# Optimization experiments

Hardware: AMD Instinct MI355X
Metric: run time of the kernel (lower is better)

The kernel has to match this reference:

```python
"""Hybrid autoregressive decoder trunk (DEPTH identical layers).

Per layer:
  h = RMSNorm(x)
  one combined input projection of h, columns partitioned into
    [MLA q-latent | MLA kv-latent | MLA shared rope key | HGRN2 q | HGRN2 forget | HGRN2 input | HGRN2 output gate | gate_A | gate_B]
  branch A: multi-head latent attention (low-rank q and kv, decoupled rotary key), causal softmax attention
  branch B: HGRN2 gated linear recurrence with state expansion (chunkwise), grouped RMSNorm and swish output gate
  merged = sigmoid(gate_A) * P_A(A) + sigmoid(gate_B) * P_B(B);  x = x + W_o merged
  x = x + W_down( silu(g) * u ),  [g, u] = causal depthwise conv3( W_up RMSNorm(x) )
Final RMSNorm.

Inputs: x (BATCH, SEQ, D_MODEL) float32, positions (BATCH, SEQ) int32, per-layer weights stacked on a leading DEPTH axis.
Output: (BATCH, SEQ, D_MODEL).
"""
import jax, jax.numpy as jnp
from jax import lax
import numpy as np

D_MODEL = 2048
BATCH = 1
SEQ = 8192
DEPTH = 4

MLA_HEADS = D_MODEL // 128
Q_LORA = 512
KV_LORA = 512
NOPE_DIM = 128
ROPE_DIM = 64
V_DIM = 128
ROPE_THETA = 10000.0
Q_BLOCK = 128
MASK_VALUE = -1e30
HGRN_HEADS = D_MODEL // 128
HGRN_DK = 128
HGRN_DV = 128
HGRN_K = HGRN_HEADS * HGRN_DK
HGRN_V = HGRN_HEADS * HGRN_DV
CHUNK = 64
MIN_FORGET = 1e-30
D_FF = ((8 * D_MODEL // 3 + 255) // 256) * 256
CONV_WIDTH = 3
EPS = 1e-6
IN_SPLITS = (Q_LORA, KV_LORA, ROPE_DIM, HGRN_K, HGRN_K, HGRN_V, HGRN_V, D_MODEL, D_MODEL)
IN_WIDTH = sum(IN_SPLITS)


def rmsnorm(x, g):
    xf = x.astype(jnp.float32)
    y = xf * lax.rsqrt(jnp.mean(xf * xf, axis=-1, keepdims=True) + EPS)
    return (y * g.astype(jnp.float32)).astype(x.dtype)


def rope_tables(positions):
    inv_freq = ROPE_THETA ** (-jnp.arange(0, ROPE_DIM, 2, dtype=jnp.float32) / ROPE_DIM)
    ang = positions.astype(jnp.float32)[..., None] * inv_freq
    return jnp.cos(ang)[:, :, None, :], jnp.sin(ang)[:, :, None, :]


def apply_rope(x, cos, sin):
    xf = x.astype(jnp.float32)
    x1, x2 = jnp.split(xf, 2, axis=-1)
    return jnp.concatenate([x1 * cos - x2 * sin, x2 * cos + x1 * sin], axis=-1).astype(x.dtype)


def causal_block_attention(q, k, v):
    B, S, H, Dqk = q.shape
    nb = S // Q_BLOCK
    scale = Dqk ** -0.5
    qb = q.reshape(B, nb, Q_BLOCK, H, Dqk).transpose(1, 0, 2, 3, 4)
    key_pos = jnp.arange(S)

    def one_block(args):
        q_blk, blk = args
        s = jnp.einsum('bqhd,bkhd->bhqk', q_blk, k).astype(jnp.float32) * scale
        q_pos = blk * Q_BLOCK + jnp.arange(Q_BLOCK)
        s = jnp.where(key_pos[None, :] <= q_pos[:, None], s, MASK_VALUE)
        p = jax.nn.softmax(s, axis=-1).astype(v.dtype)
        return jnp.einsum('bhqk,bkhd->bqhd', p, v)

    out = lax.map(one_block, (qb, jnp.arange(nb)))
    return out.transpose(1, 0, 2, 3, 4).reshape(B, S, H, v.shape[-1])


def hgrn2_chunkwise(q, k, log_f, v):
    B, S, H, DK = q.shape
    DV = v.shape[-1]
    nc = S // CHUNK

    def to_chunks(t):
        return t.astype(jnp.float32).reshape(B, nc, CHUNK, H, t.shape[-1]).transpose(1, 0, 3, 2, 4)

    qc, kc, gc, vc = to_chunks(q), to_chunks(k), to_chunks(log_f), to_chunks(v)
    causal = jnp.tril(jnp.ones((CHUNK, CHUNK), dtype=bool))[:, :, None]

    def step(state, inp):
        q_, k_, g_, v_ = inp
        b = jnp.cumsum(g_, axis=-2)
        diff = b[..., :, None, :] - b[..., None, :, :]
        decay = jnp.where(causal, jnp.exp(jnp.where(causal, diff, 0.0)), 0.0)
        scores = jnp.einsum('bhtd,bhsd,bhtsd->bhts', q_, k_, decay)
        o_intra = jnp.einsum('bhts,bhsv->bhtv', scores, v_)
        o_inter = jnp.einsum('bhtd,bhdv->bhtv', q_ * jnp.exp(b), state)
        b_last = b[..., -1:, :]
        k_dec = k_ * jnp.exp(b_last - b)
        new_state = state * jnp.exp(b_last[..., 0, :])[..., None] + jnp.einsum('bhsd,bhsv->bhdv', k_dec, v_)
        return new_state, o_intra + o_inter

    state0 = jnp.zeros((B, H, DK, DV), jnp.float32)
    _, out = lax.scan(step, state0, (qc, kc, gc, vc))
    return out.transpose(1, 0, 3, 2, 4).reshape(B, S, H, DV)


def causal_dwconv(u, w, b):
    S = u.shape[1]
    up = jnp.pad(u, ((0, 0), (CONV_WIDTH - 1, 0), (0, 0)))
    y = b
    for j in range(CONV_WIDTH):
        y = y + w[j] * up[:, j:j + S, :]
    return y


def setup_inputs(seed: int = 0) -> dict:
    key = jax.random.key(seed)
    ks = jax.random.split(key, 24)
    f32 = jnp.float32

    def nrm(k, shape, scale):
        return jax.random.normal(k, shape, f32) * scale

    def gain(k, shape):
        return 1.0 + 0.02 * jax.random.normal(k, shape, f32)

    res_scale = (2.0 * DEPTH) ** -0.5
    x = jax.random.normal(ks[0], (BATCH, SEQ, D_MODEL), f32)
    offsets = jax.random.randint(ks[1], (BATCH, 1), 0, 4096, dtype=jnp.int32)
    positions = offsets + jnp.arange(SEQ, dtype=jnp.int32)[None, :]
    return {
        "x": x,
        "positions": positions,
        "attn_norm_g": gain(ks[2], (DEPTH, D_MODEL)),
        "w_in": nrm(ks[3], (DEPTH, D_MODEL, IN_WIDTH), D_MODEL ** -0.5),
        "q_norm_g": gain(ks[4], (DEPTH, Q_LORA)),
        "w_uq": nrm(ks[5], (DEPTH, Q_LORA, MLA_HEADS * (NOPE_DIM + ROPE_DIM)), Q_LORA ** -0.5),
        "kv_norm_g": gain(ks[6], (DEPTH, KV_LORA)),
        "w_ukv": nrm(ks[7], (DEPTH, KV_LORA, MLA_HEADS * (NOPE_DIM + V_DIM)), KV_LORA ** -0.5),
        "hgrn_lb_logits": nrm(ks[8], (DEPTH, HGRN_K), 0.5),
        "hgrn_out_norm_g": gain(ks[9], (DEPTH, HGRN_DV)),
        "w_branch_a": nrm(ks[10], (DEPTH, MLA_HEADS * V_DIM, D_MODEL), (MLA_HEADS * V_DIM) ** -0.5),
        "w_branch_b": nrm(ks[11], (DEPTH, HGRN_V, D_MODEL), HGRN_V ** -0.5),
        "w_out": nrm(ks[12], (DEPTH, D_MODEL, D_MODEL), D_MODEL ** -0.5 * res_scale),
        "ffn_norm_g": gain(ks[13], (DEPTH, D_MODEL)),
        "w_up": nrm(ks[14], (DEPTH, D_MODEL, 2 * D_FF), D_MODEL ** -0.5),
        "conv_w": nrm(ks[15], (DEPTH, CONV_WIDTH, 2 * D_FF), CONV_WIDTH ** -0.5),
        "conv_b": nrm(ks[16], (DEPTH, 2 * D_FF), 0.01),
        "w_down": nrm(ks[17], (DEPTH, D_FF, D_MODEL), D_FF ** -0.5 * res_scale),
        "final_norm_g": gain(ks[18], (D_MODEL,)),
    }


def reference(x, positions, attn_norm_g, w_in, q_norm_g, w_uq, kv_norm_g, w_ukv, hgrn_lb_logits,
              hgrn_out_norm_g, w_branch_a, w_branch_b, w_out, ffn_norm_g, w_up, conv_w, conv_b,
              w_down, final_norm_g):
    B, S, _ = x.shape
    cos, sin = rope_tables(positions)
    p = jax.nn.softmax(hgrn_lb_logits.astype(jnp.float32), axis=0)
    lower_bounds = jnp.cumsum(p, axis=0) - p[0]
    split_points = [int(s) for s in np.cumsum(IN_SPLITS)[:-1]]

    for l in range(DEPTH):
        h = rmsnorm(x, attn_norm_g[l])
        proj = h @ w_in[l]
        c_q, c_kv, k_rope, hq, hf, hi, hg, gate_a, gate_b = jnp.split(proj, split_points, axis=-1)

        q = (rmsnorm(c_q, q_norm_g[l]) @ w_uq[l]).reshape(B, S, MLA_HEADS, NOPE_DIM + ROPE_DIM)
        kv = (rmsnorm(c_kv, kv_norm_g[l]) @ w_ukv[l]).reshape(B, S, MLA_HEADS, NOPE_DIM + V_DIM)
        q_nope, q_pe = q[..., :NOPE_DIM], q[..., NOPE_DIM:]
        k_nope, v = kv[..., :NOPE_DIM], kv[..., NOPE_DIM:]
        q_pe = apply_rope(q_pe, cos, sin)
        k_pe = jnp.broadcast_to(apply_rope(k_rope[:, :, None, :], cos, sin), (B, S, MLA_HEADS, ROPE_DIM))
        attn = causal_block_attention(jnp.concatenate([q_nope, q_pe], axis=-1),
                                      jnp.concatenate([k_nope, k_pe], axis=-1), v)
        attn = attn.reshape(B, S, MLA_HEADS * V_DIM)

        lb = lower_bounds[l]
        z = hf.astype(jnp.float32)
        forget = lb + (1.0 - lb) * jax.nn.sigmoid(z)
        log_f = jnp.log(jnp.maximum(forget, MIN_FORGET))
        k_in = 1.0 - forget
        rec = hgrn2_chunkwise(jax.nn.silu(hq).reshape(B, S, HGRN_HEADS, HGRN_DK),
                              k_in.reshape(B, S, HGRN_HEADS, HGRN_DK),
                              log_f.reshape(B, S, HGRN_HEADS, HGRN_DK),
                              hi.reshape(B, S, HGRN_HEADS, HGRN_DV)).astype(x.dtype)
        rec = rmsnorm(rec, hgrn_out_norm_g[l]) * jax.nn.silu(hg.reshape(B, S, HGRN_HEADS, HGRN_DV))
        rec = rec.reshape(B, S, HGRN_V)

        merged = (jax.nn.sigmoid(gate_a) * (attn @ w_branch_a[l])
                  + jax.nn.sigmoid(gate_b) * (rec @ w_branch_b[l]))
        x = x + merged @ w_out[l]

        h = rmsnorm(x, ffn_norm_g[l])
        u = causal_dwconv(h @ w_up[l], conv_w[l], conv_b[l])
        g, up = jnp.split(u, 2, axis=-1)
        x = x + (jax.nn.silu(g) * up) @ w_down[l]

    return rmsnorm(x, final_norm_g)
```

## Files before the change

### kernel.hip

```cpp
#include <hip/hip_runtime.h>
#include <cstdio>
#include <cstdint>
namespace pg8 {
#define PG8_LAS __attribute__((address_space(3)))
typedef unsigned short bf16_t;
typedef short bf16x8 __attribute__((ext_vector_type(8)));
typedef float f32x4 __attribute__((ext_vector_type(4)));
typedef unsigned u32x4 __attribute__((ext_vector_type(4)));
constexpr int BM = 256, BK = 64, HALF = 128, HTB = HALF * BK * 2  , STAGE_BYTES = 8 * HTB, NXCD = 8, WGM = 8;

__host__ __device__ __forceinline__ int lds_byte(int r, int c) { const int st = (r >> 4) * 2 + (c >> 5), rr = r & 15, cc = c & 31, ob = rr * 64 + cc * 2; return st * 1024 + (ob ^ (((ob >> 9) & 1) << 5)); }
__host__ __device__ __forceinline__ void stage_rc(int b, int& R, int& C) { const int st = b / 1024, sb = b % 1024, swz = sb ^ (((sb >> 9) & 1) << 5); R = (st >> 1) * 16 + swz / 64; C = (st & 1) * 32 + (swz % 64) / 2; }
__host__ __device__ __forceinline__ int perm32(int rho) { const int n = rho >> 4, i = rho & 15; return 8 * (i >> 2) + 4 * n + (i & 3); }

struct Unit { int pm, pn; };
struct Gemm { const bf16_t* A; const bf16_t* Bt; int M, N, K, lda, ldb; };

struct StaticOrder {
    int nM, nN, nwg, G, c;
    __host__ __device__ void init(int M, int N, int G_, int c_) { nM = M / BM; nN = N / BM; nwg = nM * nN; G = G_; c = c_; }
    __host__ __device__ bool next(int i, Unit& u) const {
        const long L = (long)i * G + c; if (L >= nwg) return false;
        int wgid = (int)L; { const int q = nwg / NXCD, r = nwg % NXCD, xcd = wgid % NXCD, off = wgid / NXCD; wgid = (xcd < r ? xcd * (q + 1) : r * (q + 1) + (xcd - r) * q) + off; }
        const int nig = WGM * nN, gid = wgid / nig, fm = gid * WGM, gsz = (nM - fm) < WGM ? (nM - fm) : WGM;
        u.pm = fm + ((wgid % nig) % gsz); u.pn = (wgid % nig) / gsz; return true;
    }
    __device__ __forceinline__ void a_ready(const Unit&) const {}
    __device__ __forceinline__ void done(const Unit&) const {}
};

__device__ __forceinline__ unsigned cvt_pk_bf16(float lo, float hi) { unsigned r; asm volatile("v_cvt_pk_bf16_f32 %0, %1, %2" : "=v"(r) : "v"(lo), "v"(hi)); return r; }
template <class Epi, class Sched, bool ALIGN_EPI = false, bool SP2 = false>
__device__ __forceinline__ void gemm_phase(PG8_LAS unsigned char* lds, const Gemm g, const Sched& S, const Epi& E) {
    int tid = threadIdx.x; asm volatile("" : "+v"(tid));
    const int wid = __builtin_amdgcn_readfirstlane(tid >> 6), lane = tid & 63, wr = wid >> 2, wc = wid & 3, fr = lane & 15, fq = lane >> 4;
    const int K = g.K, nt = K / BK;
    unsigned voffA[2], voffB[2];
#pragma unroll
    for (int i = 0; i < 2; ++i) { int R, C; stage_rc(tid * 16 + i * 8192, R, C); const int Rb = Epi::PERM ? ((R & ~31) + perm32(R & 31)) : R;
        voffA[i] = (unsigned)(R * g.lda + C) * 2u; voffB[i] = (unsigned)(Rb * g.ldb + C) * 2u; }
    const size_t kstep = (size_t)(BK * 2);
    const size_t hstepA = (size_t)HALF * g.lda * 2, hstepB = (size_t)HALF * g.ldb * 2;
    const size_t tstepA = 2 * hstepA, tstepB = 2 * hstepB;
    const unsigned ldsw = (unsigned)wid * 1024u;
    const int aoff = lds_byte(wr * 64 + fr, fq * 8), boff = lds_byte(wc * 32 + fr, fq * 8);
#define PG8_SA(b, h) (((b) * 2 + (h)) * HTB)
#define PG8_SB(b, h) ((4 + (b) * 2 + (h)) * HTB)
#define PG8_STAGE(bufoff, gbase, voff) do { _Pragma("unroll") for (int _i = 0; _i < 2; ++_i) \
        __builtin_amdgcn_global_load_lds((const unsigned*)((const char*)(gbase) + (voff)[_i]), (PG8_LAS unsigned*)(lds + (bufoff) + ldsw + _i * 8192), 16, 0, 0); } while (0)
#define PG8_LDA(dst, b, h) do { _Pragma("unroll") for (int m = 0; m < 4; ++m) _Pragma("unroll") for (int k = 0; k < 2; ++k) dst[m][k] = *(const PG8_LAS bf16x8*)(lds + PG8_SA(b, h) + aoff + m * 2048 + k * 1024); } while (0)
#define PG8_LDB(dst, b, h) do { _Pragma("unroll") for (int n = 0; n < 2; ++n) _Pragma("unroll") for (int k = 0; k < 2; ++k) dst[n][k] = *(const PG8_LAS bf16x8*)(lds + PG8_SB(b, h) + boff + n * 2048 + k * 1024); } while (0)
#define PG8_MMA(ai, bj, At, Bt) do { __builtin_amdgcn_s_setprio(1); _Pragma("unroll") for (int m = 0; m < 4; ++m) _Pragma("unroll") for (int n = 0; n < 2; ++n) _Pragma("unroll") for (int k = 0; k < 2; ++k) \
        acc[ai][bj][m][n] = __builtin_amdgcn_mfma_f32_16x16x32_bf16(Bt[n][k], At[m][k], acc[ai][bj][m][n], 0, 0, 0); __builtin_amdgcn_s_setprio(0); } while (0)
#define PG8_WAIT_V(n) asm volatile("s_waitcnt vmcnt(" #n ")" ::: "memory")
#define PG8_WAIT_L(n) asm volatile("s_waitcnt lgkmcnt(" #n ")" ::: "memory")
#define PG8_BAR __builtin_amdgcn_s_barrier()
#define PG8_SCHED __builtin_amdgcn_sched_barrier(0)
    Unit cur, nxt; int ui = 0;
    if (!S.next(0, cur)) return;
    f32x4 acc[2][2][4][2];
#pragma unroll
    for (int a = 0; a < 2; ++a)
#pragma unroll
        for (int b = 0; b < 2; ++b)
#pragma unroll
            for (int m = 0; m < 4; ++m)
#pragma unroll
                for (int n = 0; n < 2; ++n) acc[a][b][m][n] = (f32x4){0.f, 0.f, 0.f, 0.f};
    bf16x8 At[4][2], B0[2][2], B1[2][2];
    const char* cA = (const char*)g.A + (size_t)cur.pm * tstepA; const char* cB = (const char*)g.Bt + (size_t)cur.pn * tstepB;
    S.a_ready(cur);
    if constexpr (SP2) {
        PG8_STAGE(PG8_SB(0, 0), cB, voffB); PG8_STAGE(PG8_SB(0, 1), cB + hstepB, voffB); PG8_STAGE(PG8_SA(0, 0), cA, voffA); PG8_STAGE(PG8_SA(0, 1), cA + hstepA, voffA);
        if (wr == 1) PG8_BAR;
        PG8_WAIT_V(2); PG8_BAR;
        PG8_STAGE(PG8_SB(1, 0), cB + kstep, voffB); PG8_STAGE(PG8_SA(1, 0), cA + kstep, voffA); PG8_STAGE(PG8_SB(1, 1), cB + hstepB + kstep, voffB);
        PG8_WAIT_V(6); PG8_BAR;
    } else {
        PG8_STAGE(PG8_SB(0, 0), cB, voffB); PG8_STAGE(PG8_SA(0, 0), cA, voffA); PG8_STAGE(PG8_SB(0, 1), cB + hstepB, voffB); PG8_STAGE(PG8_SA(0, 1), cA + hstepA, voffA);
        if (wr == 1) PG8_BAR;
        PG8_WAIT_V(4); PG8_BAR;
        PG8_STAGE(PG8_SB(1, 0), cB + kstep, voffB); PG8_STAGE(PG8_SA(1, 0), cA + kstep, voffA); PG8_STAGE(PG8_SB(1, 1), cB + hstepB + kstep, voffB);
        PG8_WAIT_V(6); PG8_BAR;
    }
    for (;;) {
        const bool has_next = S.next(ui + 1, nxt);
        const char* nA = has_next ? (const char*)g.A + (size_t)nxt.pm * tstepA : cA; const char* nB = has_next ? (const char*)g.Bt + (size_t)nxt.pn * tstepB : cB;
        for (int t = 0; t < nt; t += 2) {
            const bool last = (t == nt - 2);
            const char* a1 = cA + (size_t)(t + 1) * kstep;
            const char* a2 = last ? nA : cA + (size_t)(t + 2) * kstep; const char* b2 = last ? nB : cB + (size_t)(t + 2) * kstep;
            const char* a3 = a2 + kstep; const char* b3 = b2 + kstep;
            if (last && has_next) S.a_ready(nxt);
            if constexpr (SP2) {
            PG8_LDB(B0, 0, 0); PG8_LDB(B1, 0, 1); PG8_SCHED; PG8_LDA(At, 0, 0); PG8_STAGE(PG8_SA(1, 1), a1 + hstepA, voffA);
            PG8_WAIT_V(8); PG8_WAIT_L(0); PG8_BAR; PG8_MMA(0, 0, At, B0); PG8_MMA(0, 1, At, B1); PG8_BAR; PG8_SCHED;
// ... 19 lines not shown
            PG8_LDA(At, 1, 1); PG8_STAGE(PG8_SA(1, 0), a3, voffA);
            PG8_BAR; PG8_WAIT_L(0); PG8_MMA(1, 0, At, B0); PG8_BAR; PG8_SCHED;
            PG8_STAGE(PG8_SB(1, 1), b3 + hstepB, voffB);
            PG8_WAIT_V(6); PG8_BAR; PG8_MMA(1, 1, At, B1); PG8_BAR;
            }
        }
        if constexpr (ALIGN_EPI) { if (wr == 0) PG8_BAR; }
        if constexpr (!Epi::AFTER_DRAIN) { E(acc, cur, wr, wc, fr, fq); S.done(cur); }
        if (!has_next) break;
#pragma unroll
        for (int a = 0; a < 2; ++a)
#pragma unroll
            for (int b = 0; b < 2; ++b)
#pragma unroll
                for (int m = 0; m < 4; ++m)
#pragma unroll
                    for (int n = 0; n < 2; ++n) acc[a][b][m][n] = (f32x4){0.f, 0.f, 0.f, 0.f};
        cur = nxt; cA = nA; cB = nB; ++ui;
        if constexpr (ALIGN_EPI) { if (wr == 1) PG8_BAR; }
    }
    PG8_WAIT_V(0);
    if constexpr (!ALIGN_EPI) { if (wr == 0) PG8_BAR; }
    PG8_BAR;
    if constexpr (Epi::AFTER_DRAIN) { E.fused(acc, cur, wr, wc, fr, fq, lds, wid, lane); S.done(cur); }
#undef PG8_SA
#undef PG8_SB
#undef PG8_STAGE
#undef PG8_LDA
#undef PG8_LDB
#undef PG8_MMA
#undef PG8_WAIT_V
#undef PG8_WAIT_L
#undef PG8_BAR
#undef PG8_SCHED
}
}

constexpr int S_ = 8192, DM = 2048, DEPTH = 4, NH = 16;
constexpr int QL = 512, KVL = 512, ROPE = 64, NOPE = 128, VD = 128;
constexpr int INW = 13376;
constexpr int DFF = 5632, DFF2 = 11264;
constexpr int NNAT = 11520;
constexpr int WINR = NNAT + 2048;
constexpr float EPS = 1e-6f;
constexpr float LOG2E = 1.4426950408889634f;
constexpr float QSCALE = 0.07216878364870323f * 1.4426950408889634f;
constexpr int NWAVES = 8, NTHR = 512;

constexpr size_t MiB = 1u << 20;
constexpr size_t WS_CTL = 0, CTL_ZERO_BYTES = 1 * MiB;
constexpr size_t WS_COS = 1 * MiB, WS_SIN = 2 * MiB, WS_LB = 3 * MiB, WS_SSQ = 4 * MiB;
constexpr size_t WS_W = 5 * MiB;
constexpr size_t LW_IN = 0, LW_UQ = 53 * MiB, LW_K = 56 * MiB, LW_V = 58 * MiB, LW_A = 60 * MiB, LW_B = 68 * MiB, LW_O = 76 * MiB, LW_UP = 84 * MiB, LW_DN = 128 * MiB, LW = 150 * MiB;
constexpr size_t WS_XN = WS_W + 4 * LW;
constexpr size_t WS_MIX = WS_XN + 32 * MiB;
constexpr size_t WS_CQKV = WS_MIX;
constexpr size_t WS_KPE = WS_CQKV + 16 * MiB;
constexpr size_t WS_HQ = WS_KPE + 1 * MiB;
constexpr size_t GSTRIDE = 32 * MiB;
constexpr size_t WS_HG = WS_HQ + GSTRIDE, WS_GA = WS_HQ + 2 * GSTRIDE, WS_GB = WS_HQ + 3 * GSTRIDE;
constexpr size_t WS_HF = WS_HQ + 4 * GSTRIDE;
constexpr size_t WS_VTH = WS_HF + 64 * MiB;
constexpr size_t WS_QN = WS_VTH + 32 * MiB;
constexpr size_t WS_QR = WS_QN + 32 * MiB;
constexpr size_t WS_KN = WS_QR + 16 * MiB;
constexpr size_t WS_VT = WS_KN + 32 * MiB;
constexpr size_t WS_ATT = WS_VT + 32 * MiB;
constexpr size_t WS_REC = WS_ATT + 32 * MiB;
constexpr size_t WS_RRAW = WS_REC + 32 * MiB;
constexpr size_t WS_HU = WS_RRAW + 64 * MiB;
constexpr size_t WS_HS = WS_HU + 128 * MiB;
constexpr size_t WS_M1 = WS_HS + 64 * MiB;
constexpr size_t WS_MRG = WS_M1 + 64 * MiB;
constexpr size_t WS_MIX_END = WS_MRG + 32 * MiB;
constexpr size_t WS_U = WS_MIX;
constexpr size_t WS_ACT = WS_U + 176 * MiB;
static_assert(WS_ACT + 88 * MiB <= WS_MIX_END, "FFN overlay fits the mixer region");
constexpr size_t WS_END = WS_MIX_END;
constexpr int CW_BAR = 4096;

constexpr int RING_OFF = 0, RING_BYTES = 131072;
constexpr int LDSCTL_OFF = RING_BYTES, MISC_OFF = LDSCTL_OFF + 320;
constexpr int LDS_BYTES = 147456;

#define GAS __attribute__((address_space(1)))
#define LAS __attribute__((address_space(3)))
typedef unsigned short bf16;
typedef unsigned v4u __attribute__((ext_vector_type(4)));
typedef unsigned v2u __attribute__((ext_vector_type(2)));
typedef float f32x4 __attribute__((ext_vector_type(4)));
typedef float f32x2 __attribute__((ext_vector_type(2)));
typedef short bf16x8 __attribute__((ext_vector_type(8)));
typedef GAS unsigned gu32;
#define LDS_WAIT() asm volatile("s_waitcnt lgkmcnt(0)" ::: "memory")
#define VM_WAIT() asm volatile("s_waitcnt vmcnt(0)" ::: "memory")
__device__ __forceinline__ unsigned f2bf(float f) { unsigned u = __builtin_bit_cast(unsigned, f); return (u + 0x7fffu + ((u >> 16) & 1u)) >> 16; }
__device__ __forceinline__ unsigned pk2(float lo, float hi) { return f2bf(lo) | (f2bf(hi) << 16); }
__device__ __forceinline__ float bflo(unsigned u) { return __builtin_bit_cast(float, u << 16); }
__device__ __forceinline__ float bfhi(unsigned u) { return __builtin_bit_cast(float, u & 0xffff0000u); }
__device__ __forceinline__ float sigm(float x) { return __builtin_amdgcn_rcpf(1.f + __builtin_amdgcn_exp2f(-LOG2E * x)); }
__device__ __forceinline__ float wave_sum(float v) {
#pragma unroll
    for (int o = 1; o < 64; o <<= 1) v += __shfl_xor(v, o);
    return v;
}
__device__ __forceinline__ float wave_max(float v) {
#pragma unroll
    for (int o = 1; o < 64; o <<= 1) v = fmaxf(v, __shfl_xor(v, o));
    return v;
}

namespace pg8 {
__device__ __forceinline__ u32x4 pack8(f32x4 a, f32x4 b) { u32x4 w; w.x = cvt_pk_bf16(a[0], a[1]); w.y = cvt_pk_bf16(a[2], a[3]); w.z = cvt_pk_bf16(b[0], b[1]); w.w = cvt_pk_bf16(b[2], b[3]); return w; }
__device__ __forceinline__ f32x4 silu4(f32x4 v) { f32x4 r; r[0] = v[0] * sigm(v[0]); r[1] = v[1] * sigm(v[1]); r[2] = v[2] * sigm(v[2]); r[3] = v[3] * sigm(v[3]); return r; }
__device__ __forceinline__ f32x4 sigm4(f32x4 v) { f32x4 r; r[0] = sigm(v[0]); r[1] = sigm(v[1]); r[2] = sigm(v[2]); r[3] = sigm(v[3]); return r; }
__device__ __forceinline__ float sum8(const float* p) { const f32x4 a = *(const f32x4*)p, b = *(const f32x4*)(p + 4); return ((a[0] + a[1]) + (a[2] + a[3])) + ((b[0] + b[1]) + (b[2] + b[3])); }
__device__ __forceinline__ void rope8(f32x4& v0, f32x4& v1, const f32x4 cs, const f32x4 sn) {
    f32x4 a, b;
    a[0] = v0[0] * cs[0] - v0[1] * sn[0]; a[1] = v0[1] * cs[0] + v0[0] * sn[0];
    a[2] = v0[2] * cs[1] - v0[3] * sn[1]; a[3] = v0[3] * cs[1] + v0[2] * sn[1];
    b[0] = v1[0] * cs[2] - v1[1] * sn[2]; b[1] = v1[1] * cs[2] + v1[0] * sn[2];
    b[2] = v1[2] * cs[3] - v1[3] * sn[3]; b[3] = v1[3] * cs[3] + v1[2] * sn[3];
    v0 = a; v1 = b;
}

struct EpiIn {
    static constexpr bool PERM = true, AFTER_DRAIN = false;
    unsigned char* ws;
    __device__ __forceinline__ void operator()(const f32x4 (&acc)[2][2][4][2], const Unit& u, int wr, int wc, int fr, int fq) const {
        const int pn = u.pn, row0 = u.pm * BM + wr * 64 + fr, lc = wc * 32 + 8 * fq;
        if (pn == 4) {
            if (wc < 2) {
                const float* COS = (const float*)(ws + WS_COS); const float* SIN = (const float*)(ws + WS_SIN); bf16_t* KPE = (bf16_t*)(ws + WS_KPE);
#pragma unroll
                for (int ai = 0; ai < 2; ++ai)
#pragma unroll
                    for (int m = 0; m < 4; ++m) { const int row = row0 + ai * HALF + m * 16;
                        f32x4 v0 = acc[ai][0][m][0], v1 = acc[ai][0][m][1];
                        const f32x4 cs = *(const f32x4*)(COS + (size_t)row * 32 + wc * 16 + 4 * fq), sn = *(const f32x4*)(SIN + (size_t)row * 32 + wc * 16 + 4 * fq);
                        rope8(v0, v1, cs, sn);
                        *(u32x4*)(KPE + (size_t)row * 64 + lc) = pack8(v0, v1);
                        if (m & 1) asm volatile("" ::: "memory"); }
            }
        } else if (pn >= 13 && pn < 21) {
            float* HF = (float*)(ws + WS_HF);
#pragma unroll
            for (int ai = 0; ai < 2; ++ai)
#pragma unroll
                for (int m = 0; m < 4; ++m) { float* rp = HF + (size_t)(row0 + ai * HALF + m * 16) * 2048 + (pn - 13) * 256 + lc;
#pragma unroll
                    for (int bj = 0; bj < 2; ++bj) { *(f32x4*)(rp + bj * HALF) = acc[ai][bj][m][0]; *(f32x4*)(rp + bj * HALF + 4) = acc[ai][bj][m][1]; } }
        } else {
            bf16_t* base; int ldc, act;
            if (pn < 4) { base = (bf16_t*)(ws + WS_CQKV) + pn * 256; ldc = 1024; act = 0; }
            else { const int gi = (pn < 13) ? 0 : ((pn - 13) >> 3), ct = (pn < 13) ? (pn - 5) : ((pn - 13) & 7);
                   base = (bf16_t*)(ws + WS_HQ + (size_t)gi * GSTRIDE) + ct * 256; ldc = 2048; act = (gi <= 1) ? 1 : 2; }
#pragma unroll
            for (int ai = 0; ai < 2; ++ai)
#pragma unroll
                for (int m = 0; m < 4; ++m) { bf16_t* rp = base + (size_t)(row0 + ai * HALF + m * 16) * ldc + lc;
#pragma unroll
                    for (int bj = 0; bj < 2; ++bj) { f32x4 v0 = acc[ai][bj][m][0], v1 = acc[ai][bj][m][1];
                        if (act == 1) { v0 = silu4(v0); v1 = silu4(v1); }
                        else if (act == 2) { v0 = sigm4(v0); v1 = sigm4(v1); }
                        *(u32x4*)(rp + bj * HALF) = pack8(v0, v1); } }
// ... 39 lines not shown
                        *(u32x4*)(base + (size_t)row * 1024 + bj * HALF) = pack8(v0, v1); }
                    if (m & 1) asm volatile("" ::: "memory"); }
        }
    }
};
struct EpiGateA {
    static constexpr bool PERM = true, AFTER_DRAIN = false;
    unsigned char* ws;
    __device__ __forceinline__ void operator()(const f32x4 (&acc)[2][2][4][2], const Unit& u, int wr, int wc, int fr, int fq) const {
        const int row0 = u.pm * BM + wr * 64 + fr, col0 = u.pn * BM + wc * 32 + 8 * fq;
        const bf16_t* G = (const bf16_t*)(ws + WS_GA); float* M1 = (float*)(ws + WS_M1);
#pragma unroll
        for (int ai = 0; ai < 2; ++ai)
#pragma unroll
            for (int m = 0; m < 4; ++m) { const size_t off = (size_t)(row0 + ai * HALF + m * 16) * 2048 + col0;
#pragma unroll
                for (int bj = 0; bj < 2; ++bj) { const u32x4 g = *(const u32x4*)(G + off + bj * HALF);
                    const f32x4 g0 = {bflo(g.x), bfhi(g.x), bflo(g.y), bfhi(g.y)}, g1 = {bflo(g.z), bfhi(g.z), bflo(g.w), bfhi(g.w)};
                    *(f32x4*)(M1 + off + bj * HALF) = acc[ai][bj][m][0] * g0; *(f32x4*)(M1 + off + bj * HALF + 4) = acc[ai][bj][m][1] * g1; }
                if (m & 1) asm volatile("" ::: "memory"); }
    }
};
struct EpiGateB {
    static constexpr bool PERM = true, AFTER_DRAIN = false;
    unsigned char* ws;
    __device__ __forceinline__ void operator()(const f32x4 (&acc)[2][2][4][2], const Unit& u, int wr, int wc, int fr, int fq) const {
        const int row0 = u.pm * BM + wr * 64 + fr, col0 = u.pn * BM + wc * 32 + 8 * fq;
        const bf16_t* G = (const bf16_t*)(ws + WS_GB); const float* M1 = (const float*)(ws + WS_M1); bf16_t* O = (bf16_t*)(ws + WS_MRG);
#pragma unroll
        for (int ai = 0; ai < 2; ++ai)
#pragma unroll
            for (int m = 0; m < 4; ++m) { const size_t off = (size_t)(row0 + ai * HALF + m * 16) * 2048 + col0;
#pragma unroll
                for (int bj = 0; bj < 2; ++bj) { const u32x4 g = *(const u32x4*)(G + off + bj * HALF);
                    const f32x4 g0 = {bflo(g.x), bfhi(g.x), bflo(g.y), bfhi(g.y)}, g1 = {bflo(g.z), bfhi(g.z), bflo(g.w), bfhi(g.w)};
                    const f32x4 m0 = *(const f32x4*)(M1 + off + bj * HALF), m1 = *(const f32x4*)(M1 + off + bj * HALF + 4);
                    *(u32x4*)(O + off + bj * HALF) = pack8(m0 + acc[ai][bj][m][0] * g0, m1 + acc[ai][bj][m][1] * g1); }
                if (m & 1) asm volatile("" ::: "memory"); }
    }
};
struct EpiRes {
    static constexpr bool PERM = true, AFTER_DRAIN = false;
    float* X;
    __device__ __forceinline__ void operator()(const f32x4 (&acc)[2][2][4][2], const Unit& u, int wr, int wc, int fr, int fq) const {
        const int row0 = u.pm * BM + wr * 64 + fr, col0 = u.pn * BM + wc * 32 + 8 * fq;
#pragma unroll
        for (int ai = 0; ai < 2; ++ai)
#pragma unroll
            for (int m = 0; m < 4; ++m) { float* rp = X + (size_t)(row0 + ai * HALF + m * 16) * 2048 + col0;
#pragma unroll
                for (int bj = 0; bj < 2; ++bj) { const f32x4 a = *(const f32x4*)(rp + bj * HALF), b = *(const f32x4*)(rp + bj * HALF + 4);
                    *(f32x4*)(rp + bj * HALF) = a + acc[ai][bj][m][0]; *(f32x4*)(rp + bj * HALF + 4) = b + acc[ai][bj][m][1]; }
                if (m & 1) asm volatile("" ::: "memory"); }
    }
};
}
#define XB_TMO      128
#define XB_XCNT(j)  (256  + 64 * (j))
#define XB_XSUB(j)  (1280 + 64 * (j))
#define XB_XGEN(j)  (2304 + 64 * (j))
#define XB_TOP      3328
#define XB_TOPGEN   3392
#define XCD_BAR_WORDS 3456
#define XB_SPIN_CAP (1u << 18)

__device__ __forceinline__ unsigned xb_ld(unsigned* p)              { return __hip_atomic_load(p, __ATOMIC_RELAXED, __HIP_MEMORY_SCOPE_AGENT); }
__device__ __forceinline__ unsigned xb_add(unsigned* p, unsigned v) { return __hip_atomic_fetch_add(p, v, __ATOMIC_RELAXED, __HIP_MEMORY_SCOPE_AGENT); }
__device__ __forceinline__ unsigned xb_xcc_id() { return (unsigned)__builtin_amdgcn_s_getreg((3 << 11) | 20) & 0xFu; }
#define XB_SPIN(cond, bar) do { unsigned _sp = 0; while (cond) { __builtin_amdgcn_s_sleep(1); \
    if ((++_sp & 255u) == 0u) { if (xb_ld(&(bar)[XB_TMO])) break; if (_sp > XB_SPIN_CAP) { atomicAdd(&(bar)[XB_TMO], 1u); break; } } } } while (0)

struct XcdBarrier {
    unsigned* bar; unsigned x;
    volatile LAS unsigned* st;
};

__device__ __forceinline__ XcdBarrier xcd_barrier_post(unsigned* bar, volatile LAS unsigned* st) {
    XcdBarrier b; b.bar = bar; b.x = xb_xcc_id(); b.st = st;
    if (threadIdx.x == 0) (void)xb_add(&bar[XB_XCNT(b.x)], 1u);
    return b;
}
__device__ __forceinline__ void xcd_barrier_complete(unsigned* bar, unsigned x, unsigned& nloc, unsigned& nx) {
    const unsigned G = gridDim.x * gridDim.y * gridDim.z;
    unsigned sum, cnt, mine, sp = 0u;
    for (;;) {
        sum = 0u; cnt = 0u; mine = 0u;
#pragma unroll
        for (unsigned j = 0; j < 16; ++j) { const unsigned c = xb_ld(&bar[XB_XCNT(j)]); sum += c; cnt += (c > 0u) ? 1u : 0u; mine = (j == x) ? c : mine; }
        if (sum == G) break;
        __builtin_amdgcn_s_sleep(1);
        if ((++sp & 255u) == 0u) { if (xb_ld(&bar[XB_TMO])) break; if (sp > XB_SPIN_CAP) { atomicAdd(&bar[XB_TMO], 1u); break; } }
    }
    nloc = mine > 0u ? mine : 1u; nx = cnt > 0u ? cnt : 1u;
}

__device__ __forceinline__ void xcd_barrier(const XcdBarrier& b) {
    asm volatile("s_waitcnt vmcnt(0)" ::: "memory");
    __syncthreads();
    if (threadIdx.x == 0) {
        GAS unsigned* gbar_ = (GAS unsigned*)b.bar; unsigned bx_ = b.x; asm volatile("" : "+s"(gbar_), "+s"(bx_)); unsigned* bar = (unsigned*)gbar_;
        __builtin_amdgcn_s_waitcnt(0);
        unsigned nloc = b.st[0], nx = b.st[1];
        if (nloc == 0u) { xcd_barrier_complete(bar, bx_, nloc, nx); b.st[0] = nloc; b.st[1] = nx; }
        const unsigned old = xb_add(&bar[XB_XSUB(bx_)], 1u);
        const unsigned gen = old / nloc;
        if (old + 1u == (gen + 1u) * nloc) {
// ... 494 lines not shown
    for (int u = tid; u < (LDS_BYTES - LDSCTL_OFF) / 4; u += NTHR) ((LAS unsigned*)(lds + LDSCTL_OFF))[u] = 0u;
    __syncthreads();
    XcdBarrier bar = xcd_barrier_post((unsigned*)(ws + WS_CTL) + CW_BAR, (volatile LAS unsigned*)(lds + MISC_OFF) + 8);
    float* X = args.out;
    if (tid < 19) ((LAS unsigned long long*)(lds + MISC_OFF + 128))[tid] = ((const __attribute__((address_space(4))) unsigned long long*)__builtin_amdgcn_kernarg_segment_ptr())[tid];
    __syncthreads();
#define INP(i) ((const float*)(((unsigned long long)(unsigned)__builtin_amdgcn_readfirstlane((int)(((LAS const unsigned long long*)(lds + MISC_OFF + 128))[i] >> 32)) << 32) | (unsigned long long)(unsigned)__builtin_amdgcn_readfirstlane((int)(unsigned)((LAS const unsigned long long*)(lds + MISC_OFF + 128))[i])))

    for (int rep = 0; rep < REPS(4); ++rep) {
        LAS float* scr = (LAS float*)(lds + RING_OFF + wave * 16384);
        constexpr int I_IN = 32 * (WINR / 32), I_UQ = 8 * 96, I_K = 8 * 64, I_V = 8 * 64, I_SQ = 32 * 64, I_UP = 32 * 352, I_DN = 88 * 64;
        constexpr int PER_LAYER = I_IN + I_UQ + I_K + I_V + 3 * I_SQ + I_UP + I_DN;
        const float* p_win = INP(I_WIN); const float* p_wuq = INP(I_WUQ); const float* p_wukv = INP(I_WUKV); const float* p_wa = INP(I_WA); const float* p_wb = INP(I_WB);
        const float* p_wo = INP(I_WO); const float* p_wup = INP(I_WUP); const float* p_wdn = INP(I_WDN); const float* p_qg = INP(I_QNG); const float* p_kvg = INP(I_KVNG);
#define T_DECODE(it, T) do { const int l_ = (it) / PER_LAYER; int r_ = (it) % PER_LAYER; unsigned char* wl_ = ws + WS_W + (size_t)l_ * LW; int kind_, nblk_; (T).scale = nullptr; \
        if (r_ < I_IN) { kind_ = 1; nblk_ = WINR / 32; (T).src = p_win + (size_t)l_ * DM * INW; (T).K = DM; (T).Nsrc = INW; (T).dst = (bf16*)(wl_ + LW_IN); } \
        else if ((r_ -= I_IN) < I_UQ) { kind_ = 2; nblk_ = 96; (T).src = p_wuq + (size_t)l_ * QL * 3072; (T).K = QL; (T).Nsrc = 3072; (T).dst = (bf16*)(wl_ + LW_UQ); (T).scale = p_qg + l_ * QL; } \
        else if ((r_ -= I_UQ) < I_K) { kind_ = 3; nblk_ = 64; (T).src = p_wukv + (size_t)l_ * KVL * 4096; (T).K = KVL; (T).Nsrc = 4096; (T).dst = (bf16*)(wl_ + LW_K); (T).scale = p_kvg + l_ * KVL; } \
        else if ((r_ -= I_K) < I_V) { kind_ = 4; nblk_ = 64; (T).src = p_wukv + (size_t)l_ * KVL * 4096; (T).K = KVL; (T).Nsrc = 4096; (T).dst = (bf16*)(wl_ + LW_V); (T).scale = p_kvg + l_ * KVL; } \
        else if ((r_ -= I_V) < I_SQ) { kind_ = 0; nblk_ = 64; (T).src = p_wa + (size_t)l_ * DM * DM; (T).K = DM; (T).Nsrc = DM; (T).dst = (bf16*)(wl_ + LW_A); } \
        else if ((r_ -= I_SQ) < I_SQ) { kind_ = 0; nblk_ = 64; (T).src = p_wb + (size_t)l_ * DM * DM; (T).K = DM; (T).Nsrc = DM; (T).dst = (bf16*)(wl_ + LW_B); } \
        else if ((r_ -= I_SQ) < I_SQ) { kind_ = 0; nblk_ = 64; (T).src = p_wo + (size_t)l_ * DM * DM; (T).K = DM; (T).Nsrc = DM; (T).dst = (bf16*)(wl_ + LW_O); } \
        else if ((r_ -= I_SQ) < I_UP) { kind_ = 5; nblk_ = 352; (T).src = p_wup + (size_t)l_ * DM * DFF2; (T).K = DM; (T).Nsrc = DFF2; (T).dst = (bf16*)(wl_ + LW_UP); } \
        else { r_ -= I_UP; kind_ = 0; nblk_ = 64; (T).src = p_wdn + (size_t)l_ * DFF * DM; (T).K = DFF; (T).Nsrc = DM; (T).dst = (bf16*)(wl_ + LW_DN); } \
        (T).k0 = 64 * (r_ / nblk_); (T).n0 = 32 * (r_ % nblk_); (T).sc = srcmap_rt(kind_, (T).n0 + (lane & 31)); } while (0)
#define T_LOAD(T, V) do { const GAS float* sp_ = (const GAS float*)(T).src + (size_t)((T).k0 + (lane >> 5)) * (T).Nsrc + ((T).sc >= 0 ? (T).sc : 0); \
        _Pragma("unroll") for (int i = 0; i < 32; ++i) (V)[i] = sp_[(size_t)(2 * i) * (T).Nsrc]; } while (0)
#define T_PROC(T, V) do { const bool z_ = (T).sc < 0; \
        if ((T).scale) { const GAS float* gp_ = (const GAS float*)(T).scale + (T).k0 + (lane >> 5); _Pragma("unroll") for (int i = 0; i < 32; ++i) (V)[i] *= gp_[2 * i]; } \
        _Pragma("unroll") for (int i = 0; i < 32; ++i) scr[(2 * i + (lane >> 5)) * 33 + (lane & 31)] = z_ ? 0.f : (V)[i]; \
        LDS_WAIT(); asm volatile("" ::: "memory"); \
        { const int c_ = lane & 7; _Pragma("unroll") for (int j = 0; j < 4; ++j) { const int n_ = (lane >> 3) + 8 * j; const LAS float* s_ = scr + (8 * c_) * 33 + n_; \
            v4u o_; o_.x = pk2(s_[0 * 33], s_[1 * 33]); o_.y = pk2(s_[2 * 33], s_[3 * 33]); o_.z = pk2(s_[4 * 33], s_[5 * 33]); o_.w = pk2(s_[6 * 33], s_[7 * 33]); \
            *(GAS v4u*)((T).dst + (size_t)((T).n0 + n_) * (T).K + (T).k0 + 8 * c_) = o_; } } \
        LDS_WAIT(); asm volatile("" ::: "memory"); } while (0)
        { TItem ta, tb; float va[32], vb[32]; int it = gw; const int NIT = DEPTH * PER_LAYER;
          if (it < NIT) { T_DECODE(it, ta); T_LOAD(ta, va); }
          while (it < NIT) {
              const int it1 = it + ngw; if (it1 < NIT) { T_DECODE(it1, tb); T_LOAD(tb, vb); }
              T_PROC(ta, va);
              if (it1 >= NIT) break;
              const int it2 = it1 + ngw; if (it2 < NIT) { T_DECODE(it2, ta); T_LOAD(ta, va); }
              T_PROC(tb, vb);
              it = it2; } }
#undef T_DECODE
#undef T_LOAD
#undef T_PROC
        { const GAS int* pos = (const GAS int*)INP(I_POS); float* COS = (float*)(ws + WS_COS); float* SIN = (float*)(ws + WS_SIN);
          for (int i = vcu * NTHR + tid; i < S_ * 32; i += G * NTHR) { const float ang = (float)pos[i >> 5] * c_invf[i & 31]; float sn, cs; sincos_f64(ang, sn, cs); COS[i] = cs; SIN[i] = sn; } }
        { const GAS float* lg = (const GAS float*)INP(I_LBL); float* LB = (float*)(ws + WS_LB);
          for (int c = vcu * NTHR + tid; c < 2048; c += G * NTHR) { const float a0 = lg[c], a1 = lg[2048 + c], a2 = lg[4096 + c], a3 = lg[6144 + c];
              const float mx = fmaxf(fmaxf(a0, a1), fmaxf(a2, a3)); const float e0 = expf(a0 - mx), e1 = expf(a1 - mx), e2 = expf(a2 - mx), e3 = expf(a3 - mx); const float inv = 1.f / (e0 + e1 + e2 + e3);
              LB[c] = 0.f; LB[2048 + c] = e1 * inv; LB[4096 + c] = (e1 + e2) * inv; LB[6144 + c] = (e1 + e2 + e3) * inv; } }
        for (int m = gw; m < S_; m += ngw) rms_row_to_bf16(INP(I_X) + (size_t)m * DM, INP(I_ANG), (bf16*)(ws + WS_XN) + (size_t)m * DM, X + (size_t)m * DM, lane);
    }
    XBAR(bar);

    for (int l = 0; l < DEPTH; ++l) {
        unsigned char* wl = ws + WS_W + (size_t)l * LW;
#define lane_l ({ int l_ = lane; asm volatile("" : "+v"(l_)); l_; })
        GAS unsigned char* wsg_ = (GAS unsigned char*)ws; GAS float* xg_ = (GAS float*)X; int Gl = G, bxl = bx, gwl = gw, ngwl = ngw, vcul = vcu;
        asm volatile("" : "+s"(wsg_), "+s"(Gl), "+s"(bxl), "+s"(gwl), "+s"(ngwl), "+s"(vcul), "+s"(xg_));
        unsigned char* wsl = (unsigned char*)wsg_; float* Xl = (float*)xg_;
        for (int rep = 0; rep < REPS(1); ++rep)
        { pg8::Gemm g{(const pg8::bf16_t*)(wsl + WS_XN), (const pg8::bf16_t*)(wl + LW_IN), S_, NNAT, DM, DM, DM}; pg8::StaticOrder S; S.init(S_, NNAT, Gl, bxl);
          pg8::EpiIn E{wsl}; pg8::gemm_phase<pg8::EpiIn, pg8::StaticOrder, true, true>(lds + RING_OFF, g, S, E); }
        { pg8::Gemm g{(const pg8::bf16_t*)(wl + LW_IN) + (size_t)NNAT * DM, (const pg8::bf16_t*)(wsl + WS_XN), 2048, S_, DM, DM, DM}; pg8::StaticOrder S; S.init(2048, S_, Gl, bxl);
          pg8::EpiStore E{(pg8::bf16_t*)(wsl + WS_VTH), S_}; pg8::gemm_phase<pg8::EpiStore, pg8::StaticOrder, true, true>(lds + RING_OFF, g, S, E); }
        XBAR(bar);
        for (int rep = 0; rep < REPS(3); ++rep) for (int m = gwl; m < S_; m += ngwl) latent_norm_row((bf16*)(wsl + WS_CQKV) + (size_t)m * 1024, lane_l);
        XBAR(bar);
        for (int rep = 0; rep < REPS(6); ++rep) {
        { pg8::Gemm g{(const pg8::bf16_t*)(wsl + WS_CQKV), (const pg8::bf16_t*)(wl + LW_UQ), S_, 3072, QL, 1024, QL}; pg8::StaticOrder S; S.init(S_, 3072, Gl, bxl);
          pg8::EpiQ E{wsl}; pg8::gemm_phase<pg8::EpiQ, pg8::StaticOrder, true, true>(lds + RING_OFF, g, S, E); }
        { pg8::Gemm g{(const pg8::bf16_t*)(wsl + WS_CQKV) + 512, (const pg8::bf16_t*)(wl + LW_K), S_, 2048, KVL, 1024, KVL}; pg8::StaticOrder S; S.init(S_, 2048, Gl, bxl);
          pg8::EpiStore E{(pg8::bf16_t*)(wsl + WS_KN), 2048}; pg8::gemm_phase<pg8::EpiStore, pg8::StaticOrder, true, true>(lds + RING_OFF, g, S, E); }
        { pg8::Gemm g{(const pg8::bf16_t*)(wl + LW_V), (const pg8::bf16_t*)(wsl + WS_CQKV) + 512, 2048, S_, KVL, KVL, 1024}; pg8::StaticOrder S; S.init(2048, S_, Gl, bxl);
          pg8::EpiStore E{(pg8::bf16_t*)(wsl + WS_VT), S_}; pg8::gemm_phase<pg8::EpiStore, pg8::StaticOrder, true, true>(lds + RING_OFF, g, S, E); }
        }
#if NAIVE_HGRN
        hgrn_naive(wsl, l, gwl, ngwl, lane_l);
        XBAR(bar);
#else
        for (int rep = 0; rep < REPS(2); ++rep) hg::pass1(wsl, lds + RING_OFF, l, vcul, Gl);
        XBAR(bar);
        for (int rep = 0; rep < REPS(2); ++rep) hg::scan(wsl, vcul * NTHR + (int)threadIdx.x, Gl * NTHR);
        XBAR(bar);
#endif
#if NAIVE_ATTN
        attn_naive(wsl, (LAS float*)(lds + RING_OFF) + wave * 192, gwl, ngwl, lane_l);
#else
        for (int rep = 0; rep < REPS(0); ++rep) fa::attn_fast(wsl, lds + RING_OFF, vcul, Gl);
#endif
#if NAIVE_HGRN
        hgrn_normgate(wsl, INP(I_HONG) + l * 128, gwl, ngwl, lane_l);
#else
        for (int rep = 0; rep < REPS(2); ++rep) hg::pass3(wsl, lds + RING_OFF, INP(I_HONG) + l * 128, l, vcul, Gl);
#endif
        XBAR(bar);
        for (int rep = 0; rep < REPS(7); ++rep) {
        { pg8::Gemm g{(const pg8::bf16_t*)(wsl + WS_ATT), (const pg8::bf16_t*)(wl + LW_A), S_, DM, DM, DM, DM}; pg8::StaticOrder S; S.init(S_, DM, Gl, bxl);
          pg8::EpiGateA E{wsl}; pg8::gemm_phase<pg8::EpiGateA, pg8::StaticOrder, true, true>(lds + RING_OFF, g, S, E); }
        { pg8::Gemm g{(const pg8::bf16_t*)(wsl + WS_REC), (const pg8::bf16_t*)(wl + LW_B), S_, DM, DM, DM, DM}; pg8::StaticOrder S; S.init(S_, DM, Gl, bxl);
          pg8::EpiGateB E{wsl}; pg8::gemm_phase<pg8::EpiGateB, pg8::StaticOrder, true, true>(lds + RING_OFF, g, S, E); }
        }
        XBAR(bar);
        { pg8::Gemm g{(const pg8::bf16_t*)(wsl + WS_MRG), (const pg8::bf16_t*)(wl + LW_O), S_, DM, DM, DM, DM}; pg8::StaticOrder S; S.init(S_, DM, Gl, bxl);
          pg8::EpiRes E{Xl}; pg8::gemm_phase<pg8::EpiRes, pg8::StaticOrder, true, true>(lds + RING_OFF, g, S, E); }
        XBAR(bar);
        for (int rep = 0; rep < REPS(3); ++rep) for (int m = gwl; m < S_; m += ngwl) rms_row_to_bf16(Xl + (size_t)m * DM, INP(I_FNG) + l * DM, (bf16*)(wsl + WS_XN) + (size_t)m * DM, nullptr, lane_l);
        XBAR(bar);
        for (int rep = 0; rep < REPS(5); ++rep)
        { pg8::Gemm g{(const pg8::bf16_t*)(wsl + WS_XN), (const pg8::bf16_t*)(wl + LW_UP), S_, DFF2, DM, DM, DM}; pg8::StaticOrder S; S.init(S_, DFF2, Gl, bxl);
          pg8::EpiStore E{(pg8::bf16_t*)(wsl + WS_U), DFF2}; pg8::gemm_phase<pg8::EpiStore, pg8::StaticOrder, true, true>(lds + RING_OFF, g, S, E); }
        XBAR(bar);
        for (int rep = 0; rep < REPS(3); ++rep) conv_gate(wsl, INP(I_CW) + (size_t)l * 3 * DFF2, INP(I_CB) + (size_t)l * DFF2, gwl, ngwl, lane_l);
        XBAR(bar);
        { pg8::Gemm g{(const pg8::bf16_t*)(wsl + WS_ACT), (const pg8::bf16_t*)(wl + LW_DN), S_, DM, DFF, DFF, DFF}; pg8::StaticOrder S; S.init(S_, DM, Gl, bxl);
          pg8::EpiRes E{Xl}; pg8::gemm_phase<pg8::EpiRes, pg8::StaticOrder, true, true>(lds + RING_OFF, g, S, E); }
        XBAR(bar);
        if (l + 1 < DEPTH) { for (int rep = 0; rep < REPS(3); ++rep) for (int m = gwl; m < S_; m += ngwl) rms_row_to_bf16(Xl + (size_t)m * DM, INP(I_ANG) + (l + 1) * DM, (bf16*)(wsl + WS_XN) + (size_t)m * DM, nullptr, lane_l);
            XBAR(bar); }
        else { for (int m = gwl; m < S_; m += ngwl) rms_row_f32(Xl + (size_t)m * DM, INP(I_FING), lane_l); }
    }
}

#undef lane_l
extern "C" void kernel_launch(void* const* d_in, const int* in_sizes, int n_in, void* d_out, int out_size, void* d_ws, size_t ws_size, hipStream_t stream) {
    static int grid = 0;
    if (grid == 0) {
        if (n_in != 19 || in_sizes[0] != S_ * DM || out_size != S_ * DM || ws_size < WS_END) { fprintf(stderr, "kernel_launch: shape/workspace mismatch (n_in %d, in0 %d, out %d, ws %zu need %zu)\n", n_in, n_in > 0 ? in_sizes[0] : -1, out_size, ws_size, (size_t)WS_END); grid = -1; return; }
        int dev = 0, cus = 0, per_cu = 0;
        if (hipGetDevice(&dev) != hipSuccess || hipDeviceGetAttribute(&cus, hipDeviceAttributeMultiprocessorCount, dev) != hipSuccess) { grid = -1; return; }
        if (hipFuncSetAttribute((const void*)mk_fwd, hipFuncAttributeMaxDynamicSharedMemorySize, LDS_BYTES) != hipSuccess) { fprintf(stderr, "kernel_launch: hipFuncSetAttribute failed\n"); grid = -1; return; }
        if (hipOccupancyMaxActiveBlocksPerMultiprocessor(&per_cu, (const void*)mk_fwd, NTHR, LDS_BYTES) != hipSuccess || per_cu < 1) { fprintf(stderr, "kernel_launch: occupancy query reports %d blocks per CU\n", per_cu); }
        (void)hipGetLastError();
        grid = cus;
    }
    if (grid < 0) return;
    if (hipMemsetAsync((char*)d_ws + WS_CTL, 0, CTL_ZERO_BYTES, stream) != hipSuccess) return;
    Args a{};
    for (int i = 0; i < 19; ++i) a.in[i] = (const float*)d_in[i];
    a.out = (float*)d_out; a.ws = (unsigned char*)d_ws;
    hipLaunchKernelGGL(mk_fwd, dim3(grid), dim3(NTHR), LDS_BYTES, stream, a);
}
```

Measured before the change: 8.487 ms.

## Fuse causal depthwise conv and SiLU gate into the up-projection GEMM epilogue

The up-projection GEMM now computes the causal width-3 depthwise conv, bias and silu(g)*u gating in its epilogue and writes the activation directly. Input row tiles overlap by two rows (mstep 254, 33 M-tiles), with two zeroed rows before XN supplying the left halo. The 256-wide N tile pairs gate and up channels through the permuted B layout. Neighbour rows are fetched with DPP shifts and an LDS exchange across waves. This removes the DFF2-wide intermediate U write/read and a separate conv pass plus one grid barrier, at the cost of a little redundant GEMM work and extra epilogue work.

```diff
diff --git a/kernel.hip b/kernel.hip
--- a/kernel.hip
+++ b/kernel.hip
@@ -14,7 +14,7 @@
 __host__ __device__ __forceinline__ int perm32(int rho) { const int n = rho >> 4, i = rho & 15; return 8 * (i >> 2) + 4 * n + (i & 3); }
 
 struct Unit { int pm, pn; };
-struct Gemm { const bf16_t* A; const bf16_t* Bt; int M, N, K, lda, ldb; };
+struct Gemm { const bf16_t* A; const bf16_t* Bt; int M, N, K, lda, ldb; int mstep = BM; };
 
 struct StaticOrder {
     int nM, nN, nwg, G, c;
@@ -41,7 +41,7 @@
         voffA[i] = (unsigned)(R * g.lda + C) * 2u; voffB[i] = (unsigned)(Rb * g.ldb + C) * 2u; }
     const size_t kstep = (size_t)(BK * 2);
     const size_t hstepA = (size_t)HALF * g.lda * 2, hstepB = (size_t)HALF * g.ldb * 2;
-    const size_t tstepA = 2 * hstepA, tstepB = 2 * hstepB;
+    const size_t tstepA = (size_t)g.mstep * g.lda * 2, tstepB = 2 * hstepB;
     const unsigned ldsw = (unsigned)wid * 1024u;
     const int aoff = lds_byte(wr * 64 + fr, fq * 8), boff = lds_byte(wc * 32 + fr, fq * 8);
 #define PG8_SA(b, h) (((b) * 2 + (h)) * HTB)
@@ -167,7 +167,7 @@
 constexpr size_t WS_COS = 1 * MiB, WS_SIN = 2 * MiB, WS_LB = 3 * MiB, WS_SSQ = 4 * MiB;
 constexpr size_t WS_W = 5 * MiB;
 constexpr size_t LW_IN = 0, LW_UQ = 53 * MiB, LW_K = 56 * MiB, LW_V = 58 * MiB, LW_A = 60 * MiB, LW_B = 68 * MiB, LW_O = 76 * MiB, LW_UP = 84 * MiB, LW_DN = 128 * MiB, LW = 150 * MiB;
-constexpr size_t WS_XN = WS_W + 4 * LW;
+constexpr size_t WS_XN = WS_W + 4 * LW + 1 * MiB;
 constexpr size_t WS_MIX = WS_XN + 32 * MiB;
 constexpr size_t WS_CQKV = WS_MIX;
 constexpr size_t WS_KPE = WS_CQKV + 16 * MiB;
@@ -226,6 +226,7 @@
 }
 
 namespace pg8 {
+typedef unsigned v2u_t __attribute__((ext_vector_type(2)));
 __device__ __forceinline__ u32x4 pack8(f32x4 a, f32x4 b) { u32x4 w; w.x = cvt_pk_bf16(a[0], a[1]); w.y = cvt_pk_bf16(a[2], a[3]); w.z = cvt_pk_bf16(b[0], b[1]); w.w = cvt_pk_bf16(b[2], b[3]); return w; }
 __device__ __forceinline__ f32x4 silu4(f32x4 v) { f32x4 r; r[0] = v[0] * sigm(v[0]); r[1] = v[1] * sigm(v[1]); r[2] = v[2] * sigm(v[2]); r[3] = v[3] * sigm(v[3]); return r; }
 __device__ __forceinline__ f32x4 sigm4(f32x4 v) { f32x4 r; r[0] = sigm(v[0]); r[1] = sigm(v[1]); r[2] = sigm(v[2]); r[3] = sigm(v[3]); return r; }
@@ -371,6 +372,56 @@
                 for (int bj = 0; bj < 2; ++bj) { const f32x4 a = *(const f32x4*)(rp + bj * HALF), b = *(const f32x4*)(rp + bj * HALF + 4);
                     *(f32x4*)(rp + bj * HALF) = a + acc[ai][bj][m][0]; *(f32x4*)(rp + bj * HALF + 4) = b + acc[ai][bj][m][1]; }
                 if (m & 1) asm volatile("" ::: "memory"); }
+    }
+};
+
+__device__ __forceinline__ float dpp_shr1(float fill, float v) { return __builtin_bit_cast(float, __builtin_amdgcn_update_dpp(__builtin_bit_cast(int, fill), __builtin_bit_cast(int, v), 0x111, 0xf, 0xf, false)); }
+__device__ __forceinline__ float dpp_shr2(float fill, float v) { return __builtin_bit_cast(float, __builtin_amdgcn_update_dpp(__builtin_bit_cast(int, fill), __builtin_bit_cast(int, v), 0x112, 0xf, 0xf, false)); }
+__device__ __forceinline__ float dpp_ror1(float v) { return __builtin_bit_cast(float, __builtin_amdgcn_update_dpp(0, __builtin_bit_cast(int, v), 0x121, 0xf, 0xf, false)); }
+__device__ __forceinline__ float dpp_ror2(float v) { return __builtin_bit_cast(float, __builtin_amdgcn_update_dpp(0, __builtin_bit_cast(int, v), 0x122, 0xf, 0xf, false)); }
+struct EpiConv {
+    static constexpr bool PERM = true, AFTER_DRAIN = false;
+    bf16_t* ACT; const float* cw; const float* cb; PG8_LAS float* EX;
+    __device__ __forceinline__ void operator()(const f32x4 (&acc)[2][2][4][2], const Unit& u, int wr, int wc, int fr, int fq) const {
+        const int lc = wc * 32 + 8 * fq;
+        if (fr >= 14) {
+#pragma unroll
+            for (int ai = 0; ai < 2; ++ai)
+#pragma unroll
+                for (int bj = 0; bj < 2; ++bj)
+#pragma unroll
+                    for (int n = 0; n < 2; ++n) *(PG8_LAS f32x4*)(EX + ((2 * ai + wr) * 2 + (fr - 14)) * 256 + bj * HALF + lc + 4 * n) = acc[ai][bj][3][n];
+        }
+        asm volatile("s_waitcnt lgkmcnt(0)" ::: "memory"); __builtin_amdgcn_s_barrier(); asm volatile("" ::: "memory");
+        const int ch0 = u.pn * HALF + lc;
+        const int trow0 = u.pm * 254 - 2 + wr * 64 + fr;
+#pragma unroll
+        for (int n = 0; n < 2; ++n) {
+            const int ch = ch0 + 4 * n;
+            const f32x4 g0 = *(const f32x4*)(cw + ch), g1 = *(const f32x4*)(cw + DFF2 + ch), g2 = *(const f32x4*)(cw + 2 * DFF2 + ch), gb = *(const f32x4*)(cb + ch);
+            const f32x4 u0 = *(const f32x4*)(cw + DFF + ch), u1 = *(const f32x4*)(cw + DFF2 + DFF + ch), u2 = *(const f32x4*)(cw + 2 * DFF2 + DFF + ch), ub = *(const f32x4*)(cb + DFF + ch);
+#pragma unroll
+            for (int ai = 0; ai < 2; ++ai) {
+                const int b = 2 * ai + wr;
+                f32x4 f1g = {0.f, 0.f, 0.f, 0.f}, f2g = f1g, f1u = f1g, f2u = f1g;
+                if (b > 0) { const PG8_LAS float* e63 = EX + ((b - 1) * 2 + 1) * 256 + lc + 4 * n; const PG8_LAS float* e2 = EX + ((b - 1) * 2 + (fr == 0 ? 0 : 1)) * 256 + lc + 4 * n;
+                    f1g = *(const PG8_LAS f32x4*)e63; f2g = *(const PG8_LAS f32x4*)e2; f1u = *(const PG8_LAS f32x4*)(e63 + HALF); f2u = *(const PG8_LAS f32x4*)(e2 + HALF); }
+#pragma unroll
+                for (int m = 0; m < 4; ++m) {
+                    const f32x4 cg = acc[ai][0][m][n], cu = acc[ai][1][m][n];
+                    if (m > 0) { const f32x4 pg = acc[ai][0][m - 1][n], pu = acc[ai][1][m - 1][n];
+#pragma unroll
+                        for (int i = 0; i < 4; ++i) { f1g[i] = dpp_ror1(pg[i]); f2g[i] = dpp_ror2(pg[i]); f1u[i] = dpp_ror1(pu[i]); f2u[i] = dpp_ror2(pu[i]); } }
+                    f32x4 r;
+#pragma unroll
+                    for (int i = 0; i < 4; ++i) { const float G = gb[i] + g0[i] * dpp_shr2(f2g[i], cg[i]) + g1[i] * dpp_shr1(f1g[i], cg[i]) + g2[i] * cg[i];
+                                                  const float U = ub[i] + u0[i] * dpp_shr2(f2u[i], cu[i]) + u1[i] * dpp_shr1(f1u[i], cu[i]) + u2[i] * cu[i];
+                                                  r[i] = G * sigm(G) * U; }
+                    const int t = trow0 + ai * HALF + m * 16;
+                    if (t >= u.pm * 254 && t < S_) { v2u_t w; w.x = cvt_pk_bf16(r[0], r[1]); w.y = cvt_pk_bf16(r[2], r[3]); *(v2u_t*)(ACT + (size_t)t * DFF + ch) = w; }
+                }
+            }
+        }
     }
 };
 }
@@ -971,6 +1022,7 @@
           for (int c = vcu * NTHR + tid; c < 2048; c += G * NTHR) { const float a0 = lg[c], a1 = lg[2048 + c], a2 = lg[4096 + c], a3 = lg[6144 + c];
               const float mx = fmaxf(fmaxf(a0, a1), fmaxf(a2, a3)); const float e0 = expf(a0 - mx), e1 = expf(a1 - mx), e2 = expf(a2 - mx), e3 = expf(a3 - mx); const float inv = 1.f / (e0 + e1 + e2 + e3);
               LB[c] = 0.f; LB[2048 + c] = e1 * inv; LB[4096 + c] = (e1 + e2) * inv; LB[6144 + c] = (e1 + e2 + e3) * inv; } }
+        for (int i = vcu * NTHR + tid; i < 2 * DM / 8; i += G * NTHR) *(GAS v4u*)(ws + WS_XN - 2 * DM * 2 + (size_t)i * 16) = (v4u){0u, 0u, 0u, 0u};
         for (int m = gw; m < S_; m += ngw) rms_row_to_bf16(INP(I_X) + (size_t)m * DM, INP(I_ANG), (bf16*)(ws + WS_XN) + (size_t)m * DM, X + (size_t)m * DM, lane);
     }
     XBAR(bar);
@@ -1030,11 +1082,10 @@
         for (int rep = 0; rep < REPS(3); ++rep) for (int m = gwl; m < S_; m += ngwl) rms_row_to_bf16(Xl + (size_t)m * DM, INP(I_FNG) + l * DM, (bf16*)(wsl + WS_XN) + (size_t)m * DM, nullptr, lane_l);
         XBAR(bar);
         for (int rep = 0; rep < REPS(5); ++rep)
-        { pg8::Gemm g{(const pg8::bf16_t*)(wsl + WS_XN), (const pg8::bf16_t*)(wl + LW_UP), S_, DFF2, DM, DM, DM}; pg8::StaticOrder S; S.init(S_, DFF2, Gl, bxl);
-          pg8::EpiStore E{(pg8::bf16_t*)(wsl + WS_U), DFF2}; pg8::gemm_phase<pg8::EpiStore, pg8::StaticOrder, true, true>(lds + RING_OFF, g, S, E); }
-        XBAR(bar);
-        for (int rep = 0; rep < REPS(3); ++rep) conv_gate(wsl, INP(I_CW) + (size_t)l * 3 * DFF2, INP(I_CB) + (size_t)l * DFF2, gwl, ngwl, lane_l);
-        XBAR(bar);
+        { pg8::Gemm g{(const pg8::bf16_t*)(wsl + WS_XN) - 2 * DM, (const pg8::bf16_t*)(wl + LW_UP), 33 * 256, DFF2, DM, DM, DM, 254}; pg8::StaticOrder S; S.init(33 * 256, DFF2, Gl, bxl);
+          pg8::EpiConv E{(pg8::bf16_t*)(wsl + WS_ACT), INP(I_CW) + (size_t)l * 3 * DFF2, INP(I_CB) + (size_t)l * DFF2, (PG8_LAS float*)(lds + LDSCTL_OFF + 1024)};
+          pg8::gemm_phase<pg8::EpiConv, pg8::StaticOrder, true, true>(lds + RING_OFF, g, S, E); }
+        xcd_barrier(bar);
         { pg8::Gemm g{(const pg8::bf16_t*)(wsl + WS_ACT), (const pg8::bf16_t*)(wl + LW_DN), S_, DM, DFF, DFF, DFF}; pg8::StaticOrder S; S.init(S_, DM, Gl, bxl);
           pg8::EpiRes E{Xl}; pg8::gemm_phase<pg8::EpiRes, pg8::StaticOrder, true, true>(lds + RING_OFF, g, S, E); }
         XBAR(bar);
```

Result: no change. 8.373 ms (-1.3%).
